# Optimization experiments

Hardware: AMD Instinct MI355X
Metric: run time of the kernel (lower is better)

## Reference

```python
import math
import jax
import jax.numpy as jnp
from jax import lax

D_MODEL = 1024
BATCH = 2
SEQ = 8192
DEPTH = 4
DEC_BATCH = 128
DEC_SEQ = 1
PAST_LEN = 8192

M_HEADDIM = 64
M_HEADS = D_MODEL // M_HEADDIM
M_INNER = M_HEADS * M_HEADDIM
M_GROUPS = 4
M_STATE = 128
CONV_W = 4
CONV_DIM = M_INNER + 2 * M_GROUPS * M_STATE
CHUNK = 128
DT_MIN = 0.001
DT_MAX = 0.1
S5_WIDTH = D_MODEL
S5_GSIZE = 16
S5_GROUPS = S5_WIDTH // S5_GSIZE
S5_STATE = 64
HEAD_DIM = 64
A_HEADS = D_MODEL // HEAD_DIM
KV_HEADS = 4
Q_PER_KV = A_HEADS // KV_HEADS
ROT_DIM = HEAD_DIM // 4
ROPE_THETA = 500000.0
WINDOW = 128
D_FF = 4 * D_MODEL
N_BRANCH = 3
EPS = 1e-6
WIN_BUF = min(WINDOW, PAST_LEN)

OFF_Z = 0
OFF_XBC = OFF_Z + M_INNER
OFF_DT = OFF_XBC + CONV_DIM
OFF_U = OFF_DT + M_HEADS
OFF_Q = OFF_U + S5_WIDTH
OFF_K = OFF_Q + A_HEADS * HEAD_DIM
OFF_V = OFF_K + KV_HEADS * HEAD_DIM
OFF_G = OFF_V + KV_HEADS * HEAD_DIM
IN_COLS = OFF_G + N_BRANCH * D_MODEL


def _rmsnorm(x, w):
    xf = x.astype(jnp.float32)
    y = xf * lax.rsqrt(jnp.mean(xf * xf, axis=-1, keepdims=True) + EPS)
    return (y * w.astype(jnp.float32)).astype(x.dtype)


def _rope(x, pos):
    half = ROT_DIM // 2
    inv_freq = jnp.exp(-(2.0 * jnp.arange(half, dtype=jnp.float32) / ROT_DIM) * math.log(ROPE_THETA))
    ang = pos.astype(jnp.float32)[:, None] * inv_freq[None, :]
    cos = jnp.cos(ang)[None, :, None, :]
    sin = jnp.sin(ang)[None, :, None, :]
    xf = x.astype(jnp.float32)
    x1 = xf[..., :half]
    x2 = xf[..., half:ROT_DIM]
    out = jnp.concatenate([x1 * cos - x2 * sin, x2 * cos + x1 * sin, xf[..., ROT_DIM:]], axis=-1)
    return out.astype(x.dtype)


def _causal_conv(xbc, buf, conv_w, conv_b):
    full = jnp.concatenate([buf.astype(xbc.dtype), xbc], axis=1)
    out = lax.conv_general_dilated(full, conv_w[:, None, :].astype(xbc.dtype), window_strides=(1,),
                                   padding='VALID', dimension_numbers=('NWC', 'WIO', 'NWC'),
                                   feature_group_count=CONV_DIM)
    return jax.nn.silu(out + conv_b.astype(xbc.dtype)), full[:, -(CONV_W - 1):]


def _ssd(x, dt, a_log, bm, cm, d_skip, h0):
    bsz, L = x.shape[0], x.shape[1]
    q = CHUNK if L % CHUNK == 0 else L
    nc = L // q
    hpg = M_HEADS // M_GROUPS
    A = -jnp.exp(a_log).reshape(M_GROUPS, hpg)
    xc = x.reshape(bsz, nc, q, M_GROUPS, hpg, M_HEADDIM)
    dtc = dt.reshape(bsz, nc, q, M_GROUPS, hpg)
    bc = bm.reshape(bsz, nc, q, M_GROUPS, M_STATE)
    cc = cm.reshape(bsz, nc, q, M_GROUPS, M_STATE)
    acum = jnp.cumsum(dtc * A, axis=2)
    acum_h = jnp.moveaxis(acum, 2, -1)
    seg = acum_h[..., :, None] - acum_h[..., None, :]
    causal = jnp.tril(jnp.ones((q, q), dtype=bool))
    decay = jnp.exp(jnp.where(causal, seg, -jnp.inf))
    cb = jnp.einsum('bctgn,bcsgn->bcgts', cc, bc)
    xdt = xc * dtc[..., None]
    y_diag = jnp.einsum('bcghts,bcsghp->bctghp', cb[:, :, :, None] * decay, xdt)
    decay_end = jnp.exp(acum[:, :, -1:] - acum)
    states = jnp.einsum('bcsgn,bcsgh,bcsghp->bcghpn', bc, decay_end * dtc, xc)
    chunk_decay = jnp.exp(acum[:, :, -1])

    def step(h, inp):
        st, dec = inp
        return h * dec[..., None, None] + st, h

    h0g = h0.reshape(bsz, M_GROUPS, hpg, M_HEADDIM, M_STATE)
    h_last, h_prev = lax.scan(step, h0g, (jnp.moveaxis(states, 1, 0), jnp.moveaxis(chunk_decay, 1, 0)))
    h_prev = jnp.moveaxis(h_prev, 0, 1)
    y_off = jnp.einsum('bctgn,bcghpn,bctgh->bctghp', cc, h_prev, jnp.exp(acum))
    y = y_diag + y_off + xc * d_skip.reshape(M_GROUPS, hpg)[:, :, None]
    return y.reshape(bsz, L, M_HEADS, M_HEADDIM), h_last.reshape(bsz, M_HEADS, M_HEADDIM, M_STATE)


def _mamba2(z, xbc, dt_raw, conv_buf, h0, conv_w, conv_b, dt_bias, a_log, m_d, m_norm_w):
    f32 = jnp.float32
    bsz, L = z.shape[0], z.shape[1]
    xbc_c, conv_new = _causal_conv(xbc, conv_buf, conv_w, conv_b)
    xbc_c = xbc_c.astype(f32)
    gn = M_GROUPS * M_STATE
    xs = xbc_c[..., :M_INNER].reshape(bsz, L, M_HEADS, M_HEADDIM)
    bm = xbc_c[..., M_INNER:M_INNER + gn].reshape(bsz, L, M_GROUPS, M_STATE)
    cm = xbc_c[..., M_INNER + gn:].reshape(bsz, L, M_GROUPS, M_STATE)
    dt = jax.nn.softplus(dt_raw.astype(f32) + dt_bias.astype(f32))
    y, h_last = _ssd(xs, dt, a_log.astype(f32), bm, cm, m_d.astype(f32), h0.astype(f32))
    y = y.reshape(bsz, L, M_INNER) * jax.nn.silu(z.astype(f32))
    yg = y.reshape(bsz, L, M_GROUPS, M_INNER // M_GROUPS)
    yg = yg * lax.rsqrt(jnp.mean(yg * yg, axis=-1, keepdims=True) + EPS)
    y = yg.reshape(bsz, L, M_INNER) * m_norm_w.astype(f32)
    return y.astype(z.dtype), conv_new, h_last.astype(h0.dtype)


def _s5(u, h0_re, h0_im, lam_re, lam_im, log_step, b_re, b_im, c_re, c_im, d_skip):
    f32 = jnp.float32
    bsz, L = u.shape[0], u.shape[1]
    uf = u.astype(f32).reshape(bsz, L, S5_GROUPS, S5_GSIZE)
    step = jnp.exp(log_step.astype(f32))[:, None]
    lr = lam_re.astype(f32)
    li = lam_im.astype(f32)
    mag = jnp.exp(lr * step)
    ab_re = mag * jnp.cos(li * step)
    ab_im = mag * jnp.sin(li * step)
    den = lr * lr + li * li
    nr = ab_re - 1.0
    ni = ab_im
    f_re = (nr * lr + ni * li) / den
    f_im = (ni * lr - nr * li) / den
    br = b_re.astype(f32)
    bi = b_im.astype(f32)
    bb_re = f_re[..., None] * br - f_im[..., None] * bi
    bb_im = f_re[..., None] * bi + f_im[..., None] * br
    bu_re = jnp.einsum('blgi,gni->blgn', uf, bb_re)
    bu_im = jnp.einsum('blgi,gni->blgn', uf, bb_im)
    a_re = jnp.broadcast_to(ab_re[None, None], (1, L, S5_GROUPS, S5_STATE))
    a_im = jnp.broadcast_to(ab_im[None, None], (1, L, S5_GROUPS, S5_STATE))

    def combine(left, right):
        ar1, ai1, br1, bi1 = left
        ar2, ai2, br2, bi2 = right
        return (ar2 * ar1 - ai2 * ai1, ar2 * ai1 + ai2 * ar1,
                ar2 * br1 - ai2 * bi1 + br2, ar2 * bi1 + ai2 * br1 + bi2)

    p_re, p_im, s_re, s_im = lax.associative_scan(combine, (a_re, a_im, bu_re, bu_im), axis=1)
    hr0 = h0_re.astype(f32)[:, None]
    hi0 = h0_im.astype(f32)[:, None]
    h_re = p_re * hr0 - p_im * hi0 + s_re
    h_im = p_re * hi0 + p_im * hr0 + s_im
    y = (jnp.einsum('gon,blgn->blgo', c_re.astype(f32), h_re)
         - jnp.einsum('gon,blgn->blgo', c_im.astype(f32), h_im))
    y = y + d_skip.astype(f32).reshape(S5_GROUPS, S5_GSIZE) * uf
    y = jax.nn.gelu(y).reshape(bsz, L, S5_WIDTH)
    return y.astype(u.dtype), h_re[:, -1].astype(h0_re.dtype), h_im[:, -1].astype(h0_im.dtype)


def _sink_attend(q, k, v, q_pos, k_pos, sinks):
    s = jnp.einsum('bntkgd,bnskd->bnkgts', q.astype(jnp.float32), k.astype(jnp.float32)) * (HEAD_DIM ** -0.5)
    dpos = q_pos[:, :, None] - k_pos[:, None, :]
    valid = (dpos >= 0) & (dpos <= WINDOW) & (k_pos[:, None, :] >= 0)
    s = jnp.where(valid[None, :, None, None], s, -jnp.inf)
    sink = sinks.astype(jnp.float32).reshape(KV_HEADS, Q_PER_KV)[None, None, :, :, None, None]
    m = jnp.maximum(jnp.max(s, axis=-1, keepdims=True), sink)
    p = jnp.exp(s - m)
    denom = jnp.sum(p, axis=-1, keepdims=True) + jnp.exp(sink - m)
    return jnp.einsum('bnkgts,bnskd->bntkgd', p / denom, v.astype(jnp.float32))


def _attn_prompt(q, k, v, sinks):
    bsz, L = q.shape[0], q.shape[1]
    nb = L // WINDOW
    qb = q.reshape(bsz, nb, WINDOW, KV_HEADS, Q_PER_KV, HEAD_DIM)
    kb = k.reshape(bsz, nb, WINDOW, KV_HEADS, HEAD_DIM)
    vb = v.reshape(bsz, nb, WINDOW, KV_HEADS, HEAD_DIM)
    pad = jnp.zeros_like(kb[:, :1])
    k_ctx = jnp.concatenate([jnp.concatenate([pad, kb[:, :-1]], axis=1), kb], axis=2)
    v_ctx = jnp.concatenate([jnp.concatenate([pad, vb[:, :-1]], axis=1), vb], axis=2)
    q_pos = jnp.arange(L, dtype=jnp.int32).reshape(nb, WINDOW)
    k_pos = (jnp.arange(nb, dtype=jnp.int32)[:, None] - 1) * WINDOW + jnp.arange(2 * WINDOW, dtype=jnp.int32)[None, :]
    o = _sink_attend(qb, k_ctx, v_ctx, q_pos, k_pos, sinks)
    return o.reshape(bsz, L, A_HEADS * HEAD_DIM).astype(q.dtype)


def _attn_sample(q, k, v, k_buf, v_buf, sinks, pos0):
    bsz, T = q.shape[0], q.shape[1]
    k_all = jnp.concatenate([k_buf.astype(k.dtype), k], axis=1)
    v_all = jnp.concatenate([v_buf.astype(v.dtype), v], axis=1)
    qb = q.reshape(bsz, 1, T, KV_HEADS, Q_PER_KV, HEAD_DIM)
    q_pos = (pos0 + jnp.arange(T, dtype=jnp.int32))[None]
    k_pos = (pos0 - WIN_BUF + jnp.arange(WIN_BUF + T, dtype=jnp.int32))[None]
    o = _sink_attend(qb, k_all[:, None], v_all[:, None], q_pos, k_pos, sinks)
    return (o.reshape(bsz, T, A_HEADS * HEAD_DIM).astype(q.dtype),
            k_all[:, -WIN_BUF:], v_all[:, -WIN_BUF:])


def _layer(x, pos0, conv_buf, ssm_h0, s5_h0r, s5_h0i, k_buf, v_buf,
           norm1_w, w_in, conv_w, conv_b, dt_bias, a_log, m_d, m_norm_w, m_proj,
           s5_lam_re, s5_lam_im, s5_log_step, s5_b_re, s5_b_im, s5_c_re, s5_c_im, s5_d, s5_glu_w,
           attn_sinks, attn_o, w_out, norm2_w, mlp_up, mlp_down):
    bsz, L, _ = x.shape
    dty = x.dtype
    h = _rmsnorm(x, norm1_w)
    proj = h @ w_in.astype(dty)
    z = proj[..., OFF_Z:OFF_XBC]
    xbc = proj[..., OFF_XBC:OFF_DT]
    dt_raw = proj[..., OFF_DT:OFF_U]
    u = proj[..., OFF_U:OFF_Q]
    q_raw = proj[..., OFF_Q:OFF_K]
    k_raw = proj[..., OFF_K:OFF_V]
    v_raw = proj[..., OFF_V:OFF_G]
    g_pre = proj[..., OFF_G:]

    y_m, conv_new, ssm_new = _mamba2(z, xbc, dt_raw, conv_buf, ssm_h0, conv_w, conv_b,
# ... rest of the reference not shown
```

## Files before the change

### kernel.hip

```cpp
#include <hip/hip_runtime.h>
#include <hip/hip_cooperative_groups.h>
#include <cstdio>
#include <cstdint>
namespace cg = cooperative_groups;

#define DI __device__ __forceinline__
typedef unsigned short bf16_t;
typedef short bf16x8 __attribute__((ext_vector_type(8)));
typedef float f32x16 __attribute__((ext_vector_type(16)));
typedef float f32x4 __attribute__((ext_vector_type(4)));
#define MFMA32(a, b, c) __builtin_amdgcn_mfma_f32_32x32x16_bf16((a), (b), (c), 0, 0, 0)
#define MFMA16(a, b, c) __builtin_amdgcn_mfma_f32_16x16x32_bf16((a), (b), (c), 0, 0, 0)

#ifndef COOP_MODE
#define COOP_MODE 1
#endif
#ifndef PROBE_DUP
#define PROBE_DUP 0
#endif

constexpr int TP = 16384, TS = 128, T = TP + TS, SEQ = 8192;
constexpr int NIN = 8720, NINP = 8960;
constexpr int SMEM_BYTES = 73728;
constexpr float EPS = 1e-6f;
// ... 26 lines not shown
constexpr size_t SZ1 = (size_t)T * 1024 * 2;
constexpr size_t WS_X = 0;
constexpr size_t WS_H = WS_X + al256((size_t)T * 1024 * 4);
constexpr size_t WS_Z = WS_H + al256(SZ1);
constexpr size_t WS_U = WS_Z + al256(SZ1);
constexpr size_t WS_Q = WS_U + al256(SZ1);
constexpr size_t WS_YM = WS_Q + al256(SZ1);
constexpr size_t WS_YS = WS_YM + al256(SZ1);
constexpr size_t WS_O = WS_YS + al256(SZ1);
constexpr size_t WS_MG = WS_O + al256(SZ1);
constexpr size_t WS_XBC = WS_MG + al256(SZ1);
constexpr size_t WS_XBT = WS_XBC + al256((size_t)T * 2048 * 2);
constexpr size_t WS_BC = WS_XBT + al256((size_t)1536 * TP * 2);
constexpr size_t WS_A2END = WS_XBC + al256((size_t)T * 4096 * 2);
constexpr size_t WS_BCEND = WS_BC + al256((size_t)TP * 1024 * 2);
constexpr size_t WS_K = WS_A2END > WS_BCEND ? WS_A2END : WS_BCEND;
constexpr size_t WS_VT = WS_K + al256((size_t)T * 256 * 2);
constexpr size_t WS_G = WS_VT + al256((size_t)T * 256 * 2);
constexpr size_t WS_DT = WS_G + al256((size_t)T * 3072 * 2);
constexpr size_t WS_ST = WS_DT + al256((size_t)T * 16 * 4);
constexpr size_t WS_CDEC = WS_ST + al256((size_t)2 * 64 * 16 * 64 * 128 * 4);
constexpr size_t WS_S5S = WS_CDEC + al256((size_t)2 * 64 * 16 * 4);
constexpr size_t WS_S5P = WS_S5S + al256((size_t)2 * 128 * 64 * 64 * 2 * 4);
constexpr size_t WS_ROPE = WS_S5P + al256((size_t)4 * 64 * 36 * 64 * 4);
constexpr size_t WS_WT = WS_ROPE + al256((size_t)8193 * 8 * 8);
constexpr size_t WS_BAR = WS_WT + al256((size_t)4 * W_LAYER * 2);
constexpr size_t WS_HP = WS_BAR + al256(4096 * 4);
constexpr size_t WS_BBT = WS_HP + al256((size_t)2 * 64 * 16 * 64 * 128 * 2);
constexpr size_t WS_TOTAL = WS_BBT + al256((size_t)4 * 64 * 128 * 16 * 2);

struct P {
  const float *x_prompt, *x_sample, *state_ssm, *state_conv, *s5_sre, *s5_sim, *cache_k, *cache_v;
  const float *norm1_w, *w_in, *conv_w, *conv_b, *dt_bias, *a_log, *m_d, *m_norm_w, *m_proj;
  const float *lam_re, *lam_im, *log_step, *b_re, *b_im, *c_re, *c_im, *s5_d, *glu_w;
  const float *sinks, *attn_o, *w_out, *norm2_w, *mlp_up, *mlp_down, *final_w;
  float* out;
  char* ws;
#define WSACC(name, type, off) __device__ __forceinline__ type* name() const { return (type*)(ws + (off)); }
  WSACC(X, float, WS_X) WSACC(H, bf16_t, WS_H) WSACC(Z, bf16_t, WS_Z) WSACC(U, bf16_t, WS_U) WSACC(Q, bf16_t, WS_Q)
  WSACC(YM, bf16_t, WS_YM) WSACC(YS, bf16_t, WS_YS) WSACC(O, bf16_t, WS_O) WSACC(MG, bf16_t, WS_MG)
  WSACC(XBC, bf16_t, WS_XBC) WSACC(XBT, bf16_t, WS_XBT) WSACC(BC, bf16_t, WS_BC) WSACC(A2, bf16_t, WS_XBC)
  WSACC(K, bf16_t, WS_K) WSACC(VT, bf16_t, WS_VT) WSACC(G, bf16_t, WS_G) WSACC(DT, float, WS_DT) WSACC(ST, float, WS_ST)
  WSACC(CDEC, float, WS_CDEC) WSACC(HP, bf16_t, WS_HP) WSACC(BBT, bf16_t, WS_BBT) WSACC(S5S, float, WS_S5S) WSACC(S5P, float, WS_S5P) WSACC(ROPE, float2, WS_ROPE) WSACC(Wt, bf16_t, WS_WT)
#undef WSACC
};

typedef float f32x2_t __attribute__((ext_vector_type(2)));
typedef __bf16 bf16x2_t __attribute__((ext_vector_type(2)));
DI unsigned pack2(float a, float b) { const f32x2_t v = {a, b}; return __builtin_bit_cast(unsigned, __builtin_convertvector(v, bf16x2_t)); }
DI bf16_t f2bf(float x) { return (bf16_t)(pack2(x, 0.f) & 0xffffu); }
DI float bf2f(bf16_t b) { return __uint_as_float(((unsigned)b) << 16); }
DI float bflo(unsigned u) { return __uint_as_float(u << 16); }
DI float bfhi(unsigned u) { return __uint_as_float(u & 0xffff0000u); }
DI float silu_f(float x) { return x / (1.f + __expf(-x)); }
DI float sigm_f(float x) { return 1.f / (1.f + __expf(-x)); }
DI float softplus_f(float x) { return x > 20.f ? x : log1pf(expf(x)); }
DI float gelu_tanh(float x) { float y = 0.7978845608028654f * (x + 0.044715f * x * x * x); float t = 1.f - 2.f / (__expf(2.f * y) + 1.f); return 0.5f * x * (1.f + t); }
DI int crow(int i, int lh) { return (i & 3) + 8 * (i >> 2) + 4 * lh; }
DI int launder(int x) { asm volatile("" : "+v"(x)); return x; }
DI int tidx() { int t = __builtin_amdgcn_workitem_id_x(); asm volatile("" : "+v"(t)); return t; }
DI int launder_s(int x) { asm volatile("" : "+s"(x)); return x; }
DI float wave_sum(float v) {
#pragma unroll
  for (int o = 32; o >= 1; o >>= 1) v += __shfl_xor(v, o);
  return v;
}
DI float wave_max(float v) {
#pragma unroll
  for (int o = 32; o >= 1; o >>= 1) v = fmaxf(v, __shfl_xor(v, o));
  return v;
}
DI bf16x8 u4_to_bf8(uint4 v) { return __builtin_bit_cast(bf16x8, v); }
DI void zero16(f32x16& a) {
#pragma unroll
  for (int i = 0; i < 16; ++i) a[i] = 0.f;
}

constexpr int LDT = 40;
constexpr int GNB = 4;
DI void gemm_mainloop(const bf16_t* __restrict__ A, int lda, const bf16_t* __restrict__ B, int ldb, int K,
                      f32x16 (&acc)[2][GNB], char* smem) {
  bf16_t* sa = (bf16_t*)smem;
  bf16_t* sb = sa + 2 * 128 * LDT;
  const int tid = tidx(), lane = tid & 63, w = __builtin_amdgcn_readfirstlane(tid >> 6), wm = w & 1, wn = w >> 1, lr = lane & 31, lh = lane >> 5;
  const int r0 = tid >> 2, ch = (tid & 3) * 8;
  const bf16_t* ap = A + (size_t)r0 * lda + ch;
  const bf16_t* bp = B + (size_t)r0 * ldb + ch;
  uint4 pa0, pa1, pb0, pb1, pb2, pb3;
  uint4 qa0, qa1, qb0, qb1, qb2, qb3;
#define GLOADS(R, k0)                                                                                      \
  R##a0 = *(const uint4*)(ap + (k0)); R##a1 = *(const uint4*)(ap + (size_t)64 * lda + (k0));               \
  R##b0 = *(const uint4*)(bp + (k0)); R##b1 = *(const uint4*)(bp + (size_t)64 * ldb + (k0));               \
  R##b2 = *(const uint4*)(bp + (size_t)128 * ldb + (k0)); R##b3 = *(const uint4*)(bp + (size_t)192 * ldb + (k0));
#define SSTORES(R, bufi)                                                                                   \
  { bf16_t* da = sa + (bufi)*128 * LDT; bf16_t* db = sb + (bufi)*256 * LDT;                                \
    *(uint4*)(da + (r0)*LDT + ch) = R##a0; *(uint4*)(da + (r0 + 64) * LDT + ch) = R##a1;                   \
    *(uint4*)(db + (r0)*LDT + ch) = R##b0; *(uint4*)(db + (r0 + 64) * LDT + ch) = R##b1;                   \
    *(uint4*)(db + (r0 + 128) * LDT + ch) = R##b2; *(uint4*)(db + (r0 + 192) * LDT + ch) = R##b3; }
#define COMPUTE(bufi)                                                                                      \
  { const bf16_t* ca = sa + (bufi)*128 * LDT + (wm * 64 + lr) * LDT + lh * 8;                              \
    const bf16_t* cb = sb + (bufi)*256 * LDT + (wn * 128 + lr) * LDT + lh * 8;                             \
    _Pragma("unroll") for (int kk = 0; kk < 2; ++kk) {                                                     \
      const bf16x8 af0 = *(const bf16x8*)(ca + kk * 16), af1 = *(const bf16x8*)(ca + 32 * LDT + kk * 16);  \
      _Pragma("unroll") for (int ni = 0; ni < GNB; ++ni) {                                                 \
        const bf16x8 bfr = *(const bf16x8*)(cb + ni * 32 * LDT + kk * 16);                                 \
        acc[0][ni] = MFMA32(af0, bfr, acc[0][ni]); acc[1][ni] = MFMA32(af1, bfr, acc[1][ni]); } } }
  const int nk = K >> 5;
  const int klast = (nk - 1) * 32;
  GLOADS(p, 0)
  __syncthreads();
// ... 221 lines not shown
        for (int i = 0; i < 16; ++i) {
          const int r = rb_ + (i & 3) + 8 * (i >> 2);
          const float v = acc[mi][ni][i];
          if (nt < 12) {
            const int ch = (n0 - 1024) + cc;
            if (r >= TP) p.out[OFF_CONVS + ((size_t)(l * 128 + (r - TP)) * 3 + 2) * 2048 + ch] = v;
            else { const int t = r & 8191; if (t >= 8189) p.out[OFF_CONVP + ((size_t)(l * 2 + (r >> 13)) * 3 + (t - 8189)) * 2048 + ch] = v; }
          } else {
            const size_t ob = (nt == 20) ? OFF_KS : OFF_VS, obp = (nt == 20) ? OFF_KP : OFF_VP;
            if (r >= TP) p.out[ob + ((size_t)(l * 128 + (r - TP)) * 128 + 127) * 256 + cc] = v;
            else p.out[obp + ((size_t)(l * 2 + (r >> 13)) * 128 + ((r & 8191) - 8064)) * 256 + cc] = v;
          }
        }
        __builtin_amdgcn_sched_barrier(0);
      }
  }
  if (nt == 21) {
#pragma unroll
    for (int mi = 0; mi < 2; ++mi)
#pragma unroll
      for (int ni = 0; ni < GNB; ++ni) {
        bf16_t* d = sT + (wn * 128 + ni * 32 + lr) * 136 + wm * 64 + mi * 32 + 4 * lh;
#pragma unroll
        for (int ig = 0; ig < 4; ++ig)
          *(uint2*)(d + 8 * ig) = make_uint2(pack2(acc[mi][ni][4 * ig], acc[mi][ni][4 * ig + 1]), pack2(acc[mi][ni][4 * ig + 2], acc[mi][ni][4 * ig + 3]));
      }
    __syncthreads();
#pragma unroll 4
    for (int it = 0; it < 16; ++it) {
      const int idx = tid + 256 * it, c = idx >> 4, chunk = idx & 15;
      *(uint4*)(p.VT() + (size_t)c * T + m0 + chunk * 8) = *(const uint4*)(sT + c * 136 + chunk * 8);
    }
    return;
  }
  stage_tile(sT, acc, wm, wn, lr, lh);
  __syncthreads();
  bf16_t* dst; int ld;
  if (nt < 4) { dst = p.Z() + n0; ld = 1024; }
  else if (nt < 12) { dst = p.XBC() + (n0 - 1024); ld = 2048; }
  else if (nt < 16) { dst = p.U() + (n0 - 3072); ld = 1024; }
  else if (nt < 20) { dst = p.Q() + (n0 - 4096); ld = 1024; }
  else if (nt == 20) { dst = p.K(); ld = 256; }
  else { dst = p.G() + (n0 - 5632); ld = 3072; }
  tile_writeout(dst + (size_t)m0 * ld, ld, sT);
}

DI void conv_job(const P& p, int l, int job, char* smem) {
  const int ct = job & 31, tt = job >> 5;
  const int ch0 = ct * 64, tokb = tt * 128;
  bf16_t* sT = (bf16_t*)smem;
  const int tid = tidx();
  const float* cw = p.conv_w + (size_t)l * 4 * 2048;
  __syncthreads();
#pragma unroll
  for (int it = 0; it < 4; ++it) {
    const int item = tid + 256 * it, tl = item >> 3, chk = item & 7, ch = ch0 + chk * 8, row = tokb + tl, t = row & 8191;
    float a[8];
    {
      const float4 b0 = *(const float4*)(p.conv_b + l * 2048 + ch), b1 = *(const float4*)(p.conv_b + l * 2048 + ch + 4);
      a[0] = b0.x; a[1] = b0.y; a[2] = b0.z; a[3] = b0.w; a[4] = b1.x; a[5] = b1.y; a[6] = b1.z; a[7] = b1.w;
    }
#pragma unroll
    for (int j = 0; j < 4; ++j) {
      if (t - 3 + j >= 0) {
        const uint4 rv = *(const uint4*)(p.XBC() + (size_t)(row - 3 + j) * 2048 + ch);
        const float4 w0 = *(const float4*)(cw + j * 2048 + ch), w1 = *(const float4*)(cw + j * 2048 + ch + 4);
        a[0] += bflo(rv.x) * w0.x; a[1] += bfhi(rv.x) * w0.y; a[2] += bflo(rv.y) * w0.z; a[3] += bfhi(rv.y) * w0.w;
        a[4] += bflo(rv.z) * w1.x; a[5] += bfhi(rv.z) * w1.y; a[6] += bflo(rv.w) * w1.z; a[7] += bfhi(rv.w) * w1.w;
      }
    }
#pragma unroll
    for (int j = 0; j < 8; ++j) a[j] = silu_f(a[j]);
    if (ct >= 16) *(uint4*)(p.BC() + (size_t)row * 1024 + (ch - 1024)) = make_uint4(pack2(a[0], a[1]), pack2(a[2], a[3]), pack2(a[4], a[5]), pack2(a[6], a[7]));
    if (ct < 24) {
#pragma unroll
      for (int j = 0; j < 8; ++j) sT[(chk * 8 + j) * 136 + (tl ^ (chk << 3))] = f2bf(a[j]);
    }
  }
  if (ct < 24) {
    __syncthreads();
#pragma unroll
    for (int it = 0; it < 4; ++it) {
      const int item = tid + 256 * it, r = item >> 4, chk = item & 15;
      *(uint4*)(p.XBT() + (size_t)(ch0 + r) * TP + tokb + chk * 8) = *(const uint4*)(sT + r * 136 + ((chk ^ (r >> 3)) << 3));
    }
  }
}

DI void chunk_acum(const P& p, int l, int head, int tok0, float* sAc, float* sDt, float& alast) {
  const int lane = tidx() & 63;
  const float Ah = -expf(p.a_log[l * 16 + head]);
  const float d0 = p.DT()[(size_t)(tok0 + 2 * lane) * 16 + head], d1 = p.DT()[(size_t)(tok0 + 2 * lane + 1) * 16 + head];
  const float a0 = d0 * Ah, a1 = d1 * Ah;
  float s = a0 + a1;
#pragma unroll
  for (int off = 1; off < 64; off <<= 1) { const float tv = __shfl_up(s, off); if (lane >= off) s += tv; }
  const float excl = s - (a0 + a1);
  sAc[2 * lane] = excl + a0; sAc[2 * lane + 1] = s;
  sDt[2 * lane] = d0; sDt[2 * lane + 1] = d1;
  alast = __shfl(s, 63);
}

DI void ssd_a_job(const P& p, int l, int job, char* smem) {
  const int head = job & 15, c = (job >> 4) & 63, b = job >> 10, g = head >> 2;
  const int tok0 = b * SEQ + c * 128;
  bf16_t* sXT = (bf16_t*)smem;
  bf16_t* sBT = sXT + 64 * 136;
  float* sW = (float*)(sBT + 128 * 136);
  float* sAc = sW + 128;
  float* sDt = sAc + 128;
  const int tid = tidx(), lane = tid & 63, w = __builtin_amdgcn_readfirstlane(tid >> 6), lr = lane & 31, lh = lane >> 5;
  __syncthreads();
  if (w == 0) {
    float alast;
    chunk_acum(p, l, head, tok0, sAc, sDt, alast);
    sW[2 * lane] = sDt[2 * lane] * __expf(alast - sAc[2 * lane]);
    sW[2 * lane + 1] = sDt[2 * lane + 1] * __expf(alast - sAc[2 * lane + 1]);
    if (lane == 0) p.CDEC()[(b * 64 + c) * 16 + head] = __expf(alast);
  }
  __syncthreads();
#pragma unroll
// ... 375 lines not shown
      if (mode != 0) {
#pragma unroll
        for (int i = 0; i < 16; ++i) {
          const int t = tb * 32 + crow(i, lh);
          sH[t * 136 + k * 32 + lr] = f2bf(acc[k][i]);
          sH[t * 136 + 64 + k * 32 + lr] = f2bf(acc[2 + k][i]);
        }
      }
    }
  }
  if (lh == 0) {
#pragma unroll
    for (int k = 0; k < 2; ++k) {
      const int n = k * 32 + lr;
      if (mode == 0) *(float2*)(p.S5S() + (((size_t)(b * 128 + c) * 64 + g) * 64 + n) * 2) = make_float2(cr_[k], ci_[k]);
      if (mode == 1 && c == 127) {
        p.out[OFF_S5RP + ((size_t)(l * 2 + b) * 64 + g) * 64 + n] = cr_[k];
        p.out[OFF_S5IP + ((size_t)(l * 2 + b) * 64 + g) * 64 + n] = ci_[k];
      }
      if (mode == 2) {
        p.out[OFF_S5RS + ((size_t)(l * 128 + b) * 64 + g) * 64 + n] = cr_[k];
        p.out[OFF_S5IS + ((size_t)(l * 128 + b) * 64 + g) * 64 + n] = ci_[k];
      }
    }
  }
  if (mode == 0) continue;
  const int nrb = (mode == 2) ? 1 : 4;
  __builtin_amdgcn_fence(__ATOMIC_RELEASE, "wavefront");
  __builtin_amdgcn_wave_barrier();
  __builtin_amdgcn_fence(__ATOMIC_ACQUIRE, "wavefront");
  for (int rb = 0; rb < nrb; ++rb) {
    f32x4 a4 = {0.f, 0.f, 0.f, 0.f};
#pragma unroll
    for (int kk = 0; kk < 4; ++kk) {
      const bf16x8 af = *(const bf16x8*)(sH + (rb * 16 + o) * 136 + kk * 32 + quad * 8);
      a4 = MFMA16(af, cf[kk], a4);
    }
#pragma unroll
    for (int jj = 0; jj < 4; ++jj) {
      const int t = rb * 16 + quad * 4 + jj;
      if (t < Q) {
        const size_t idx = (size_t)(row0 + t) * 1024 + g * 16 + o;
        const float y = a4[jj] + dsk * bf2f(p.U()[idx]);
        p.YS()[idx] = f2bf(gelu_tanh(y));
      }
    }
  }
  __builtin_amdgcn_fence(__ATOMIC_RELEASE, "wavefront");
  __builtin_amdgcn_wave_barrier();
  }
}

DI void attn_prompt_job(const P& p, int l, int job, char* smem) {
  const int head = job & 15, blk = (job >> 4) & 63, b = job >> 10, kvh = head >> 2;
  bf16_t* sK = (bf16_t*)smem;
  bf16_t* sVt = sK + 256 * 72;
  const int tid = tidx(), lane = tid & 63, w = __builtin_amdgcn_readfirstlane(tid >> 6), lr = lane & 31, lh = lane >> 5;
  const int tokc0 = b * SEQ + blk * 128 - 128;
  __syncthreads();
#pragma unroll
  for (int it = 0; it < 8; ++it) {
    const int item = tid + 256 * it, row = item >> 3, chk = item & 7;
    uint4 v = make_uint4(0u, 0u, 0u, 0u);
    if (blk > 0 || row >= 128) v = *(const uint4*)(p.K() + (size_t)(tokc0 + row) * 256 + kvh * 64 + chk * 8);
    *(uint4*)(sK + row * 72 + chk * 8) = v;
  }
#pragma unroll
  for (int it = 0; it < 8; ++it) {
    const int item = tid + 256 * it, d = item >> 5, chk = item & 31;
    uint4 v = make_uint4(0u, 0u, 0u, 0u);
    if (blk > 0 || chk >= 16) v = *(const uint4*)(p.VT() + (size_t)(kvh * 64 + d) * T + tokc0 + chk * 8);
    *(uint4*)(sVt + d * 264 + chk * 8) = v;
  }
  __syncthreads();
  const int qtok = b * SEQ + blk * 128 + 32 * w + lr;
  bf16x8 qf[4];
#pragma unroll
  for (int kk = 0; kk < 4; ++kk) qf[kk] = *(const bf16x8*)(p.Q() + (size_t)qtok * 1024 + head * 64 + kk * 16 + lh * 8);
  f32x16 st[5];
#pragma unroll
  for (int x = 0; x < 5; ++x) {
    zero16(st[x]);
#pragma unroll
    for (int kk = 0; kk < 4; ++kk) {
      const bf16x8 af = *(const bf16x8*)(sK + (32 * (w + x) + lr) * 72 + kk * 16 + lh * 8);
      st[x] = MFMA32(af, qf[kk], st[x]);
    }
  }
  const float sink = p.sinks[l * 16 + head];
  const int qi = 128 + 32 * w + lr;
  float m = sink;
#pragma unroll
  for (int x = 0; x < 5; ++x)
#pragma unroll
    for (int i = 0; i < 16; ++i) {
      const int kj = 32 * (w + x) + crow(i, lh);
      const bool valid = (kj <= qi) && (kj >= qi - 128) && (blk > 0 || kj >= 128);
      const float s = valid ? st[x][i] * 0.125f : -1e30f;
      st[x][i] = s;
      m = fmaxf(m, s);
    }
  m = fmaxf(m, __shfl_xor(m, 32));
  float sum = 0.f;
#pragma unroll
  for (int x = 0; x < 5; ++x)
#pragma unroll
    for (int i = 0; i < 16; ++i) { const float pv = __expf(st[x][i] - m); st[x][i] = pv; sum += pv; }
  sum += __shfl_xor(sum, 32);
  const float inv = 1.f / (sum + __expf(sink - m));
  f32x16 ot[2];
  zero16(ot[0]); zero16(ot[1]);
#pragma unroll
  for (int x = 0; x < 5; ++x)
#pragma unroll
    for (int s = 0; s < 2; ++s) {
      const uint4 pu = make_uint4(pack2(st[x][8 * s] * inv, st[x][8 * s + 1] * inv), pack2(st[x][8 * s + 2] * inv, st[x][8 * s + 3] * inv),
                                  pack2(st[x][8 * s + 4] * inv, st[x][8 * s + 5] * inv), pack2(st[x][8 * s + 6] * inv, st[x][8 * s + 7] * inv));
      const bf16x8 pf = u4_to_bf8(pu);
#pragma unroll
      for (int pb = 0; pb < 2; ++pb) {
        const bf16_t* vp = sVt + (pb * 32 + lr) * 264 + 32 * (w + x) + 16 * s + 4 * lh;
        const uint2 lo = *(const uint2*)vp, hi2 = *(const uint2*)(vp + 8);
        ot[pb] = MFMA32(u4_to_bf8(make_uint4(lo.x, lo.y, hi2.x, hi2.y)), pf, ot[pb]);
      }
    }
#pragma unroll
  for (int pb = 0; pb < 2; ++pb)
#pragma unroll
    for (int ig = 0; ig < 4; ++ig) {
      const int d0 = pb * 32 + 8 * ig + 4 * lh;
      *(uint2*)(p.O() + (size_t)qtok * 1024 + head * 64 + d0) = make_uint2(pack2(ot[pb][4 * ig], ot[pb][4 * ig + 1]), pack2(ot[pb][4 * ig + 2], ot[pb][4 * ig + 3]));
    }
}

DI void attn_sample_job(const P& p, int l, int job, char* smem) {
  const int kvh = job & 3, b = job >> 2;
  const int tid = tidx(), lane = tid & 63, w = __builtin_amdgcn_readfirstlane(tid >> 6);
  const int head = kvh * 4 + w, row = TP + b;
  float* sQ = (float*)smem;
  float* sP = sQ + 256;
  const size_t cbase = ((size_t)(l * 128 + b) * 128) * 256 + kvh * 64;
  const float4* kc4 = (const float4*)(p.cache_k + cbase);
  const float4* vc4 = (const float4*)(p.cache_v + cbase);
  float4* ko4 = (float4*)(p.out + OFF_KS + cbase);
  float4* vo4 = (float4*)(p.out + OFF_VS + cbase);
  __syncthreads();
  for (int idx = tid; idx < 127 * 16; idx += 256) {
    const int j = idx >> 4, q4 = idx & 15;
    ko4[j * 64 + q4] = kc4[(j + 1) * 64 + q4];
    vo4[j * 64 + q4] = vc4[(j + 1) * 64 + q4];
  }
  const float qd = bf2f(p.Q()[(size_t)row * 1024 + head * 64 + lane]);
  sQ[w * 64 + lane] = qd;
  __syncthreads();
  float s0 = 0.f, s1 = 0.f;
#pragma unroll 4
  for (int d4 = 0; d4 < 16; ++d4) {
    const float4 q4 = ((const float4*)(sQ + w * 64))[d4];
    const float4 k0 = kc4[lane * 64 + d4], k1 = kc4[(lane + 64) * 64 + d4];
    s0 += q4.x * k0.x + q4.y * k0.y + q4.z * k0.z + q4.w * k0.w;
    s1 += q4.x * k1.x + q4.y * k1.y + q4.z * k1.z + q4.w * k1.w;
  }
  s0 *= 0.125f; s1 *= 0.125f;
  const float s2 = wave_sum(qd * bf2f(p.K()[(size_t)row * 256 + kvh * 64 + lane])) * 0.125f;
  const float sink = p.sinks[l * 16 + head];
  float m = fmaxf(fmaxf(s0, s1), fmaxf(s2, sink));
  m = wave_max(m);
  const float p0 = __expf(s0 - m), p1 = __expf(s1 - m), p2 = __expf(s2 - m);
  const float sum = wave_sum(p0 + p1);
  const float inv = 1.f / (sum + p2 + __expf(sink - m));
  sP[w * 132 + lane] = p0 * inv; sP[w * 132 + 64 + lane] = p1 * inv;
  __syncthreads();
  const float* vc = p.cache_v + cbase + lane;
  float o = 0.f;
#pragma unroll 8
  for (int j = 0; j < 128; ++j) o += sP[w * 132 + j] * vc[(size_t)j * 256];
  o += p2 * inv * bf2f(p.VT()[(size_t)(kvh * 64 + lane) * T + row]);
  p.O()[(size_t)row * 1024 + head * 64 + lane] = f2bf(o);
}

template <int PASS>
DI void merge_pass(const P& p, const bf16_t* A, const bf16_t* Wt, int m0, int n0, char* smem) {
  m0 = launder_s(m0); n0 = launder_s(n0);
  const int tid = tidx(), lane = tid & 63, w = __builtin_amdgcn_readfirstlane(tid >> 6), wm = w & 1, wn = w >> 1, lr = lane & 31, lh = lane >> 5;
  f32x16 acc[2][GNB];
// ... 172 lines not shown
  XcdBarrier b; b.bar = bar; b.x = xb_xcc_id(); b.st = st;
  if (threadIdx.x == 0) (void)xb_add(&bar[XB_XCNT(b.x)], 1u);
  return b;
}
DI void xcd_barrier_complete(unsigned* bar, unsigned x, unsigned& nloc, unsigned& nx) {
  const unsigned G = gridDim.x * gridDim.y * gridDim.z;
  unsigned sum, cnt, mine, sp = 0u;
  for (;;) {
    sum = 0u; cnt = 0u; mine = 0u;
#pragma unroll
    for (unsigned j = 0; j < 16; ++j) { const unsigned c = xb_ld(&bar[XB_XCNT(j)]); sum += c; cnt += (c > 0u) ? 1u : 0u; mine = (j == x) ? c : mine; }
    if (sum == G) break;
    __builtin_amdgcn_s_sleep(1);
    if ((++sp & 255u) == 0u) { if (xb_ld(&bar[XB_TMO])) break; if (sp > XB_SPIN_CAP) { atomicAdd(&bar[XB_TMO], 1u); break; } }
  }
  nloc = mine > 0u ? mine : 1u; nx = cnt > 0u ? cnt : 1u;
}
DI void xcd_barrier(const XcdBarrier& b) {
  asm volatile("s_waitcnt vmcnt(0)" ::: "memory");
  __syncthreads();
  if (threadIdx.x == 0) {
    unsigned* bar = b.bar;
    __builtin_amdgcn_s_waitcnt(0);
    unsigned nloc = b.st[0], nx = b.st[1];
    if (nloc == 0u) { xcd_barrier_complete(bar, b.x, nloc, nx); b.st[0] = nloc; b.st[1] = nx; }
    const unsigned old = xb_add(&bar[XB_XSUB(b.x)], 1u);
    const unsigned gen = old / nloc;
    if (old + 1u == (gen + 1u) * nloc) {
      __builtin_amdgcn_fence(__ATOMIC_RELEASE, "agent");
      asm volatile("s_waitcnt vmcnt(0)" ::: "memory");
      const unsigned og = xb_add(&bar[XB_TOP], 1u);
      const unsigned tg = og / nx;
      if (og + 1u == (tg + 1u) * nx) xb_add(&bar[XB_TOPGEN], 1u);
      else XB_SPIN(xb_ld(&bar[XB_TOPGEN]) == tg, bar);
      __builtin_amdgcn_fence(__ATOMIC_ACQUIRE, "agent");
      xb_add(&bar[XB_XGEN(b.x)], 1u);
      asm volatile("s_waitcnt vmcnt(0)" ::: "memory");
    } else {
      XB_SPIN(xb_ld(&bar[XB_XGEN(b.x)]) == gen, bar);
      __builtin_amdgcn_fence(__ATOMIC_ACQUIRE, "agent");
      asm volatile("s_waitcnt vmcnt(0)" ::: "memory");
    }
  }
  __syncthreads();
}

constexpr int NPHASE = 1 + 4 * 11;
DI void phase_jobs(int ph, int& nstd, int& nother) {
  nstd = 0;
  if (ph == 0) { nother = 22272 + 64 + 257 + 4128; return; }
  const int s = (ph - 1) % 11;
  switch (s) {
    case 0: nstd = 129 * 35; nother = 0; break;
    case 1: nother = 512 + 512 + 2048 + 4096 + 2048 + 2048; break;
    case 2: nother = 2048; break;
    case 3: nother = 256 + 32; break;
    case 4: nother = 512 + 2048; break;
    case 5: nstd = 512; nother = 512; break;
    case 6: nstd = 512; nother = 512; break;
    case 7: nother = 4128; break;
    case 8: nstd = 2048; nother = 2048; break;
    case 9: nstd = 512; nother = 512; break;
    default: nother = 4128; break;
  }
}
DI void run_std_job(const P& p, int ph, int job, char* smem) {
  const int l = (ph - 1) / 11, s = (ph - 1) % 11;
  const bf16_t* wl = p.Wt() + (size_t)l * W_LAYER;
  switch (s) {
    case 0: inproj_job(p, l, job, smem); break;
    case 5: merge_job(p, l, job, smem); break;
    case 6: resid_gemm_job(p, p.MG(), 1024, wl + WO_WOUT, 1024, job, smem); break;
    case 8: up_job(p, l, job, smem); break;
    default: resid_gemm_job(p, p.A2(), 4096, wl + WO_DOWN, 4096, job, smem); break;
  }
}
DI void run_job(const P& p, int ph, int job, char* smem) {
  if (ph == 0) {
    if (job < 22272) { prep_weight_job(p, job, smem); return; }
    job -= 22272;
    if (job < 64) { prep_s5_job(p, job); return; }
    job -= 64;
    if (job < 257) { prep_rope_job(p, job); return; }
    job -= 257;
    norm_job(p, job, p.norm1_w, true, false);
    return;
  }
  const int l = (ph - 1) / 11, s = (ph - 1) % 11;
  const bf16_t* wl = p.Wt() + (size_t)l * W_LAYER;
  const int w = __builtin_amdgcn_readfirstlane(tidx() >> 6);
  switch (s) {
    case 1:
      if (job < 512) { for (int rr = 0; rr < (PROBE_DUP == 11 ? 3 : 1); ++rr) ssd_sample_job(p, l, job, smem); break; }
      job -= 512;
      if (job < 512) { attn_sample_job(p, l, job, smem); break; }
      job -= 512;
      if (job < 2048) { for (int rr = 0; rr < (PROBE_DUP == 8 ? 3 : 1); ++rr) attn_prompt_job(p, l, job, smem); break; }
      job -= 2048;
      if (job < 4096) { for (int rr = 0; rr < (PROBE_DUP == 9 ? 3 : 1); ++rr) conv_job(p, l, job, smem); break; }
      job -= 4096;
      if (job < 2048) { const int wj = job * 4 + w; s5_wave_job(p, l, 0, wj >> 12, wj & 63, ((wj >> 6) & 63) * 2, 2, nullptr); break; }
      job -= 2048;
      { const int wj = job * 4 + w; __syncthreads(); s5_wave_job(p, l, 2, wj >> 6, wj & 63, 0, 1, (bf16_t*)smem + w * 64 * 136); }
      break;
    case 2: ssd_a_job(p, l, job, smem); break;
    case 3:
      if (job < 256) ssd_scan_job(p, l, job);
      else s5_scan_job(p, l, job - 256);
      break;
    case 4:
      if (job < 512) { for (int rr = 0; rr < (PROBE_DUP == 16 ? 3 : 1); ++rr) ssd_c_job(p, l, job, smem); break; }
      job -= 512;
      { const int wj = job * 4 + w; __syncthreads(); s5_wave_job(p, l, 1, wj >> 12, wj & 63, ((wj >> 6) & 63) * 2, 2, (bf16_t*)smem + w * 64 * 136); }
      break;
    case 5: skinny_merge_job(p, l, job, smem); break;
    case 6: skinny_resid_job(p, p.MG(), 1024, wl + WO_WOUT, 1024, job, smem); break;
    case 7: norm_job(p, job, p.norm2_w + l * 1024, false, false); break;
    case 8: skinny_up_job(p, l, job, smem); break;
    case 9: skinny_resid_job(p, p.A2(), 4096, wl + WO_DOWN, 4096, job, smem); break;
    default:
      if (l == 3) norm_job(p, job, p.final_w, false, true);
      else norm_job(p, job, p.norm1_w + (l + 1) * 1024, false, false);
      break;
  }
}

template <bool COOP>
__global__ void __launch_bounds__(256, 2) mega(P p, int ph0, int ph1) {
  __shared__ __attribute__((aligned(16))) char smem[SMEM_BYTES];
  __shared__ uint4 xb_words;
  XcdBarrier xb;
  if (COOP) {
    if (threadIdx.x == 0) xb_words = make_uint4(0u, 0u, 0u, 0u);
    __syncthreads();
    xb = xcd_barrier_post((unsigned*)(p.ws + WS_BAR), (volatile LAS unsigned*)&xb_words);
  }
  const int G = (int)gridDim.x;
  for (int ph = ph0; ph < ph1; ++ph) {
    int nstd, nother;
    phase_jobs(ph, nstd, nother);
    int reps = 1;
#if PROBE_DUP
    { const int s_ = (ph == 0) ? -1 : (ph - 1) % 11;
      if (PROBE_DUP == 1 && (s_ == 0 || s_ == 5 || s_ == 8)) reps = 2;
      if (PROBE_DUP == 2 && (s_ == 1 || s_ == 2 || s_ == 4)) reps = 2;
      if (PROBE_DUP == 6 && s_ == 4) reps = 2;
      if (PROBE_DUP == 13 && s_ == 8) reps = 2;
      if (PROBE_DUP == 14 && s_ == 2) reps = 3;
      if (PROBE_DUP == 15 && (s_ == 6 || s_ == 9)) reps = 1;
      if (PROBE_DUP == 7 && s_ == 1) reps = 2; }
#endif
// ... 43 lines not shown
```

Baseline: 7.413 ms.

## Share K/V tile across GQA heads in prompt attention; hoist conv weights; fast rcp

Each prompt attention job now loads the K and V^T window for one KV head into LDS once and loops over the four query heads that share it. Before, four separate jobs each reloaded the same tile. This cuts the job count for that part of the phase from 2048 to 512, which reduces redundant global loads but gives fewer, longer jobs and may hurt load balance. The conv job also hoists the bias and filter weights out of the per-token loop, and silu, sigmoid and gelu now use the hardware reciprocal approximation instead of a divide.

```diff
diff --git a/kernel.hip b/kernel.hip
--- a/kernel.hip
+++ b/kernel.hip
@@ -102,10 +102,11 @@
 DI float bf2f(bf16_t b) { return __uint_as_float(((unsigned)b) << 16); }
 DI float bflo(unsigned u) { return __uint_as_float(u << 16); }
 DI float bfhi(unsigned u) { return __uint_as_float(u & 0xffff0000u); }
-DI float silu_f(float x) { return x / (1.f + __expf(-x)); }
-DI float sigm_f(float x) { return 1.f / (1.f + __expf(-x)); }
+DI float frcp(float x) { return __builtin_amdgcn_rcpf(x); }
+DI float silu_f(float x) { return x * frcp(1.f + __expf(-x)); }
+DI float sigm_f(float x) { return frcp(1.f + __expf(-x)); }
 DI float softplus_f(float x) { return x > 20.f ? x : log1pf(expf(x)); }
-DI float gelu_tanh(float x) { float y = 0.7978845608028654f * (x + 0.044715f * x * x * x); float t = 1.f - 2.f / (__expf(2.f * y) + 1.f); return 0.5f * x * (1.f + t); }
+DI float gelu_tanh(float x) { float y = 0.7978845608028654f * (x + 0.044715f * x * x * x); float t = 1.f - 2.f * frcp(__expf(2.f * y) + 1.f); return 0.5f * x * (1.f + t); }
 DI int crow(int i, int lh) { return (i & 3) + 8 * (i >> 2) + 4 * lh; }
 DI int launder(int x) { asm volatile("" : "+v"(x)); return x; }
 DI int tidx() { int t = __builtin_amdgcn_workitem_id_x(); asm volatile("" : "+v"(t)); return t; }
@@ -433,21 +434,29 @@
   const int tid = tidx();
   const float* cw = p.conv_w + (size_t)l * 4 * 2048;
   __syncthreads();
+  const int chk = tid & 7, ch = ch0 + chk * 8;
+  float wt[4][8], bs[8];
+  {
+    const float4 b0 = *(const float4*)(p.conv_b + l * 2048 + ch), b1 = *(const float4*)(p.conv_b + l * 2048 + ch + 4);
+    bs[0] = b0.x; bs[1] = b0.y; bs[2] = b0.z; bs[3] = b0.w; bs[4] = b1.x; bs[5] = b1.y; bs[6] = b1.z; bs[7] = b1.w;
+#pragma unroll
+    for (int j = 0; j < 4; ++j) {
+      const float4 w0 = *(const float4*)(cw + j * 2048 + ch), w1 = *(const float4*)(cw + j * 2048 + ch + 4);
+      wt[j][0] = w0.x; wt[j][1] = w0.y; wt[j][2] = w0.z; wt[j][3] = w0.w; wt[j][4] = w1.x; wt[j][5] = w1.y; wt[j][6] = w1.z; wt[j][7] = w1.w;
+    }
+  }
 #pragma unroll
   for (int it = 0; it < 4; ++it) {
-    const int item = tid + 256 * it, tl = item >> 3, chk = item & 7, ch = ch0 + chk * 8, row = tokb + tl, t = row & 8191;
+    const int item = tid + 256 * it, tl = item >> 3, row = tokb + tl, t = row & 8191;
     float a[8];
-    {
-      const float4 b0 = *(const float4*)(p.conv_b + l * 2048 + ch), b1 = *(const float4*)(p.conv_b + l * 2048 + ch + 4);
-      a[0] = b0.x; a[1] = b0.y; a[2] = b0.z; a[3] = b0.w; a[4] = b1.x; a[5] = b1.y; a[6] = b1.z; a[7] = b1.w;
-    }
+#pragma unroll
+    for (int j = 0; j < 8; ++j) a[j] = bs[j];
 #pragma unroll
     for (int j = 0; j < 4; ++j) {
       if (t - 3 + j >= 0) {
         const uint4 rv = *(const uint4*)(p.XBC() + (size_t)(row - 3 + j) * 2048 + ch);
-        const float4 w0 = *(const float4*)(cw + j * 2048 + ch), w1 = *(const float4*)(cw + j * 2048 + ch + 4);
-        a[0] += bflo(rv.x) * w0.x; a[1] += bfhi(rv.x) * w0.y; a[2] += bflo(rv.y) * w0.z; a[3] += bfhi(rv.y) * w0.w;
-        a[4] += bflo(rv.z) * w1.x; a[5] += bfhi(rv.z) * w1.y; a[6] += bflo(rv.w) * w1.z; a[7] += bfhi(rv.w) * w1.w;
+        a[0] += bflo(rv.x) * wt[j][0]; a[1] += bfhi(rv.x) * wt[j][1]; a[2] += bflo(rv.y) * wt[j][2]; a[3] += bfhi(rv.y) * wt[j][3];
+        a[4] += bflo(rv.z) * wt[j][4]; a[5] += bfhi(rv.z) * wt[j][5]; a[6] += bflo(rv.w) * wt[j][6]; a[7] += bfhi(rv.w) * wt[j][7];
       }
     }
 #pragma unroll
@@ -929,7 +938,7 @@
 }
 
 DI void attn_prompt_job(const P& p, int l, int job, char* smem) {
-  const int head = job & 15, blk = (job >> 4) & 63, b = job >> 10, kvh = head >> 2;
+  const int kvh = job & 3, blk = (job >> 2) & 63, b = job >> 8;
   bf16_t* sK = (bf16_t*)smem;
   bf16_t* sVt = sK + 256 * 72;
   const int tid = tidx(), lane = tid & 63, w = __builtin_amdgcn_readfirstlane(tid >> 6), lr = lane & 31, lh = lane >> 5;
@@ -951,27 +960,31 @@
   }
   __syncthreads();
   const int qtok = b * SEQ + blk * 128 + 32 * w + lr;
+#pragma unroll 1
+  for (int hq = 0; hq < 4; ++hq) {
+  const int head = kvh * 4 + hq;
+  const int lrq = launder(lr), lhq = launder(lh);
   bf16x8 qf[4];
 #pragma unroll
-  for (int kk = 0; kk < 4; ++kk) qf[kk] = *(const bf16x8*)(p.Q() + (size_t)qtok * 1024 + head * 64 + kk * 16 + lh * 8);
+  for (int kk = 0; kk < 4; ++kk) qf[kk] = *(const bf16x8*)(p.Q() + (size_t)qtok * 1024 + head * 64 + kk * 16 + lhq * 8);
   f32x16 st[5];
 #pragma unroll
   for (int x = 0; x < 5; ++x) {
     zero16(st[x]);
 #pragma unroll
     for (int kk = 0; kk < 4; ++kk) {
-      const bf16x8 af = *(const bf16x8*)(sK + (32 * (w + x) + lr) * 72 + kk * 16 + lh * 8);
+      const bf16x8 af = *(const bf16x8*)(sK + (32 * (w + x) + lrq) * 72 + kk * 16 + lhq * 8);
       st[x] = MFMA32(af, qf[kk], st[x]);
     }
   }
   const float sink = p.sinks[l * 16 + head];
-  const int qi = 128 + 32 * w + lr;
+  const int qi = 128 + 32 * w + lrq;
   float m = sink;
 #pragma unroll
   for (int x = 0; x < 5; ++x)
 #pragma unroll
     for (int i = 0; i < 16; ++i) {
-      const int kj = 32 * (w + x) + crow(i, lh);
+      const int kj = 32 * (w + x) + crow(i, lhq);
       const bool valid = (kj <= qi) && (kj >= qi - 128) && (blk > 0 || kj >= 128);
       const float s = valid ? st[x][i] * 0.125f : -1e30f;
       st[x][i] = s;
@@ -996,7 +1009,7 @@
       const bf16x8 pf = u4_to_bf8(pu);
 #pragma unroll
       for (int pb = 0; pb < 2; ++pb) {
-        const bf16_t* vp = sVt + (pb * 32 + lr) * 264 + 32 * (w + x) + 16 * s + 4 * lh;
+        const bf16_t* vp = sVt + (pb * 32 + lrq) * 264 + 32 * (w + x) + 16 * s + 4 * lhq;
         const uint2 lo = *(const uint2*)vp, hi2 = *(const uint2*)(vp + 8);
         ot[pb] = MFMA32(u4_to_bf8(make_uint4(lo.x, lo.y, hi2.x, hi2.y)), pf, ot[pb]);
       }
@@ -1005,9 +1018,10 @@
   for (int pb = 0; pb < 2; ++pb)
 #pragma unroll
     for (int ig = 0; ig < 4; ++ig) {
-      const int d0 = pb * 32 + 8 * ig + 4 * lh;
+      const int d0 = pb * 32 + 8 * ig + 4 * lhq;
       *(uint2*)(p.O() + (size_t)qtok * 1024 + head * 64 + d0) = make_uint2(pack2(ot[pb][4 * ig], ot[pb][4 * ig + 1]), pack2(ot[pb][4 * ig + 2], ot[pb][4 * ig + 3]));
     }
+  }
 }
 
 DI void attn_sample_job(const P& p, int l, int job, char* smem) {
@@ -1286,7 +1300,7 @@
   const int s = (ph - 1) % 11;
   switch (s) {
     case 0: nstd = 129 * 35; nother = 0; break;
-    case 1: nother = 512 + 512 + 2048 + 4096 + 2048 + 2048; break;
+    case 1: nother = 512 + 512 + 512 + 4096 + 2048 + 2048; break;
     case 2: nother = 2048; break;
     case 3: nother = 256 + 32; break;
     case 4: nother = 512 + 2048; break;
@@ -1329,8 +1343,8 @@
       job -= 512;
       if (job < 512) { attn_sample_job(p, l, job, smem); break; }
       job -= 512;
-      if (job < 2048) { for (int rr = 0; rr < (PROBE_DUP == 8 ? 3 : 1); ++rr) attn_prompt_job(p, l, job, smem); break; }
-      job -= 2048;
+      if (job < 512) { attn_prompt_job(p, l, job, smem); break; }
+      job -= 512;
       if (job < 4096) { for (int rr = 0; rr < (PROBE_DUP == 9 ? 3 : 1); ++rr) conv_job(p, l, job, smem); break; }
       job -= 4096;
       if (job < 2048) { const int wj = job * 4 + w; s5_wave_job(p, l, 0, wj >> 12, wj & 63, ((wj >> 6) & 63) * 2, 2, nullptr); break; }
```

Result: faster. 7.203 ms (-2.8%).
